# Kernel tuning notes

Hardware: AMD Instinct MI355X
Metric: run time of the kernel (lower is better)

Reference implementation:

```python
import math
import jax, jax.numpy as jnp
from jax import lax

D_MODEL = 1024
BATCH = 2
SEQ = 8192
DEPTH = 4

GRID_W = 64
CTX_LEN = 256

N_ATTN_LAYERS = (DEPTH + 1) // 2
N_SSM_LAYERS = DEPTH // 2

ATTN_WIDTH = D_MODEL // 2
HEAD_DIM = 64
N_Q_HEADS = ATTN_WIDTH // HEAD_DIM
N_KV_HEADS = 2
Q_PER_KV = N_Q_HEADS // N_KV_HEADS
KV_WIDTH = N_KV_HEADS * HEAD_DIM
Q_BLOCK = 128
ROPE_THETA = 10000.0
GMLP_WIDTH = D_MODEL // 2
GMLP_CHUNK = 128
GMLP_GROUPS = 4
GMLP_GROUP_DIM = GMLP_WIDTH // GMLP_GROUPS
MIX_IN = ATTN_WIDTH + 2 * KV_WIDTH + 2 * GMLP_WIDTH
MIX_OUT = ATTN_WIDTH + GMLP_WIDTH
SSM_INNER = 2 * D_MODEL
SSM_HEAD_DIM = 64
SSM_HEADS = SSM_INNER // SSM_HEAD_DIM
SSM_GROUPS = 4
SSM_STATE = 128
SSM_CONV = 3
SSM_CHUNK = 128
SSM_BC_WIDTH = SSM_GROUPS * SSM_STATE
SSM_CONV_DIM = SSM_INNER + 2 * SSM_BC_WIDTH
SSM_IN = SSM_INNER + SSM_CONV_DIM + 2 * SSM_HEADS
FFN_HIDDEN = -(-8 * D_MODEL // (3 * 256)) * 256
NORM_EPS = 1e-6


def rms_norm(x, g):
    xf = x.astype(jnp.float32)
    y = xf * lax.rsqrt(jnp.mean(xf * xf, axis=-1, keepdims=True) + NORM_EPS)
    return (y * g.astype(jnp.float32)).astype(x.dtype)


def adaln(cond, w, b):
    return jnp.split(jax.nn.silu(cond) @ w + b, 6, axis=-1)


def modulate(h, shift, scale):
    return h * (1 + scale) + shift


def axial_rope_tables(rows):
    t = jnp.arange(rows * GRID_W)
    row = (t // GRID_W).astype(jnp.float32)
    col = (t % GRID_W).astype(jnp.float32)
    n_freq = HEAD_DIM // 4
    inv = ROPE_THETA ** (-jnp.arange(n_freq, dtype=jnp.float32) / n_freq)
    ang = jnp.concatenate([row[:, None] * inv, col[:, None] * inv], axis=-1)
    return jnp.cos(ang), jnp.sin(ang)


def apply_rope(x, cos, sin):
    half = HEAD_DIM // 2
    x1 = x[..., :half].astype(jnp.float32)
    x2 = x[..., half:].astype(jnp.float32)
    cs = cos[None, :, None, :]
    sn = sin[None, :, None, :]
    return jnp.concatenate([x1 * cs - x2 * sn, x2 * cs + x1 * sn], axis=-1).astype(x.dtype)


def gqa_attend(q, k, v):
    s = jnp.einsum("bqkgd,btkd->bkgqt", q, k).astype(jnp.float32) * (HEAD_DIM ** -0.5)
    p = jax.nn.softmax(s, axis=-1).astype(v.dtype)
    return jnp.einsum("bkgqt,btkd->bqkgd", p, v)


def latent_attention(q, k, v, k_ctx, v_ctx):
    b, s = q.shape[:2]
    k_all = jnp.concatenate([k_ctx, k], axis=1)
    v_all = jnp.concatenate([v_ctx, v], axis=1)
    qb = q.reshape(b, s // Q_BLOCK, Q_BLOCK, N_KV_HEADS, Q_PER_KV, HEAD_DIM).transpose(1, 0, 2, 3, 4, 5)
    o = lax.map(lambda qi: gqa_attend(qi, k_all, v_all), qb)
    return o.transpose(1, 0, 2, 3, 4, 5).reshape(b, s, ATTN_WIDTH)


def spatial_gating(u, v, norm_g, w_s, b_s):
    b, l, _ = u.shape
    vn = rms_norm(v.reshape(b, l, GMLP_GROUPS, GMLP_GROUP_DIM), norm_g.reshape(GMLP_GROUPS, GMLP_GROUP_DIM))
    vc = vn.reshape(b, l // GMLP_CHUNK, GMLP_CHUNK, GMLP_GROUPS, GMLP_GROUP_DIM)
    s = jnp.einsum("gpq,bnqgc->bnpgc", w_s, vc) + b_s.T[None, None, :, :, None]
    return u * s.reshape(b, l, GMLP_WIDTH)


def attn_gmlp_mixer(hx, hc, w_in, w_out, q_g, k_g, sgu_g, sgu_w, sgu_b, cos, sin):
    def project(h):
        b, l = h.shape[:2]
        p = h @ w_in
        q, k, v, gm = jnp.split(p, [ATTN_WIDTH, ATTN_WIDTH + KV_WIDTH, ATTN_WIDTH + 2 * KV_WIDTH], axis=-1)
        q = rms_norm(q.reshape(b, l, N_Q_HEADS, HEAD_DIM), q_g)
        k = rms_norm(k.reshape(b, l, N_KV_HEADS, HEAD_DIM), k_g)
        v = v.reshape(b, l, N_KV_HEADS, HEAD_DIM)
        gu, gv = jnp.split(jax.nn.gelu(gm), 2, axis=-1)
        return q, k, v, gu, gv

    b, l = hx.shape[:2]
    lc = hc.shape[1]
    qx, kx, vx, ux, gx = project(hx)
    qc, kc, vc, uc, gc = project(hc)
    qx = apply_rope(qx, cos, sin)
    kx = apply_rope(kx, cos, sin)
    att_x = latent_attention(qx.reshape(b, l, N_KV_HEADS, Q_PER_KV, HEAD_DIM), kx, vx, kc, vc)
    att_c = gqa_attend(qc.reshape(b, lc, N_KV_HEADS, Q_PER_KV, HEAD_DIM), kc, vc).reshape(b, lc, ATTN_WIDTH)
    sg_x = spatial_gating(ux, gx, sgu_g, sgu_w, sgu_b)
    sg_c = spatial_gating(uc, gc, sgu_g, sgu_w, sgu_b)
    out_x = jnp.concatenate([att_x, sg_x], axis=-1) @ w_out
    out_c = jnp.concatenate([att_c, sg_c], axis=-1) @ w_out
    return out_x, out_c


def depthwise_conv(x, w, b):
    k = w.shape[0]
    y = lax.conv_general_dilated(x, w[:, None, :].astype(x.dtype), window_strides=(1,),
                                 padding=[((k - 1) // 2, k // 2)],
                                 dimension_numbers=("NWC", "WIO", "NWC"),
                                 feature_group_count=x.shape[-1])
    return y + b


def ssd_scan(x, dt, a, bm, cm, h0):
    b, l, h, p = x.shape
    g, n = bm.shape[2], bm.shape[3]
    r = h // g
    nc = l // SSM_CHUNK
    L = SSM_CHUNK
    xd = (x * dt[..., None]).reshape(b, nc, L, g, r, p)
    da = (dt * a).reshape(b, nc, L, g, r).transpose(0, 3, 4, 1, 2)
    bc = bm.reshape(b, nc, L, g, n)
    cc = cm.reshape(b, nc, L, g, n)
    a_cs = jnp.cumsum(da, axis=-1)
    lower = jnp.tril(jnp.ones((L, L), dtype=bool))
    seg = jnp.where(lower, a_cs[..., :, None] - a_cs[..., None, :], -jnp.inf)
    decay_in = jnp.exp(seg)
    cb = jnp.einsum("bclgn,bcsgn->bgcls", cc, bc)
    y_diag = jnp.einsum("bgcls,bgrcls,bcsgrp->bclgrp", cb, decay_in, xd)
    decay_to_end = jnp.exp(a_cs[..., -1:] - a_cs)
    chunk_states = jnp.einsum("bcsgn,bgrcs,bcsgrp->cbgrpn", bc, decay_to_end, xd)
    chunk_decay = jnp.exp(a_cs[..., -1]).transpose(3, 0, 1, 2)

    def step(state, inp):
        s_c, dec = inp
        return state * dec[..., None, None] + s_c, state

    h_final, h_start = lax.scan(step, h0.reshape(b, g, r, p, n), (chunk_states, chunk_decay))
    y_off = jnp.einsum("bclgn,cbgrpn,bgrcl->bclgrp", cc, h_start, jnp.exp(a_cs))
    y = (y_diag + y_off).reshape(b, l, h, p)
    return y, h_final.reshape(b, h, p, n)


def maybe_flip(t, rev):
    return jnp.flip(t, axis=1) if rev else t


def ssd_mixer(hx, hc, w_in, conv_w, conv_b, dt_bias, a_log, d_skip, norm_g, w_out):
    a = -jnp.exp(a_log.astype(jnp.float32))

    def prep(h):
        b, l = h.shape[:2]
        p = h @ w_in
        z, xbc, dt = jnp.split(p, [SSM_INNER, SSM_INNER + SSM_CONV_DIM], axis=-1)
        xbc = jax.nn.silu(depthwise_conv(xbc, conv_w, conv_b))
        xs, bm, cm = jnp.split(xbc, [SSM_INNER, SSM_INNER + SSM_BC_WIDTH], axis=-1)
        xs = xs.reshape(b, l, SSM_HEADS, SSM_HEAD_DIM).astype(jnp.float32)
        bm = bm.reshape(b, l, SSM_GROUPS, SSM_STATE).astype(jnp.float32)
        cm = cm.reshape(b, l, SSM_GROUPS, SSM_STATE).astype(jnp.float32)
        dt = jax.nn.softplus(dt.astype(jnp.float32).reshape(b, l, 2, SSM_HEADS) + dt_bias.astype(jnp.float32))
        return z, xs, bm, cm, dt

    zx, xx, bx, cx, dtx = prep(hx)
    zc, xc, bc, cc, dtc = prep(hc)
    b = hx.shape[0]
    d = d_skip.astype(jnp.float32)[:, None]
    y_x = d * xx
    y_c = d * xc
    for direction in range(2):
        rev = direction == 1
        h0 = jnp.zeros((b, SSM_HEADS, SSM_HEAD_DIM, SSM_STATE), jnp.float32)
        yc_d, hc_d = ssd_scan(maybe_flip(xc, rev), maybe_flip(dtc[:, :, direction], rev), a[direction],
                              maybe_flip(bc, rev), maybe_flip(cc, rev), h0)
        yx_d, _ = ssd_scan(maybe_flip(xx, rev), maybe_flip(dtx[:, :, direction], rev), a[direction],
                           maybe_flip(bx, rev), maybe_flip(cx, rev), hc_d)
        y_c = y_c + maybe_flip(yc_d, rev)
        y_x = y_x + maybe_flip(yx_d, rev)

    def finish(y, z):
        b_, l_ = z.shape[:2]
        y = y.reshape(b_, l_, SSM_INNER) * jax.nn.silu(z.astype(jnp.float32))
        y = rms_norm(y.reshape(b_, l_, SSM_GROUPS, SSM_INNER // SSM_GROUPS),
                     norm_g.reshape(SSM_GROUPS, SSM_INNER // SSM_GROUPS)).reshape(b_, l_, SSM_INNER)
        return y.astype(z.dtype) @ w_out

    return finish(y_x, zx), finish(y_c, zc)


def swiglu(h, w_in, w_out):
    g, u = jnp.split(h @ w_in, 2, axis=-1)
    return (jax.nn.silu(g) * u) @ w_out


def setup_inputs(seed: int = 0) -> dict:
    key = jax.random.key(seed)
    ks = jax.random.split(key, 28)
    f32 = jnp.float32

    def nrm(k, shape, fan_in):
        return jax.random.normal(k, shape, f32) * fan_in ** -0.5

    def gain(k, shape):
        return 1.0 + 0.05 * jax.random.normal(k, shape, f32)

    dt0 = jnp.exp(jax.random.uniform(ks[22], (N_SSM_LAYERS, 2, SSM_HEADS), f32, math.log(1e-3), math.log(1e-1)))
    return {
        "x": jax.random.normal(ks[0], (BATCH, SEQ, D_MODEL), f32),
        "c": jax.random.normal(ks[1], (BATCH, D_MODEL), f32),
        "ctx": jax.random.normal(ks[2], (BATCH, CTX_LEN, D_MODEL), f32),
        "c_ctx": jax.random.normal(ks[3], (D_MODEL,), f32),
        "ada_w": nrm(ks[4], (DEPTH, D_MODEL, 6 * D_MODEL), D_MODEL),
        "ada_b": 0.02 * jax.random.normal(ks[5], (DEPTH, 6 * D_MODEL), f32),
        "norm1_g": gain(ks[6], (DEPTH, D_MODEL)),
        "norm2_g": gain(ks[7], (DEPTH, D_MODEL)),
        "ffn_w_in": nrm(ks[8], (DEPTH, D_MODEL, 2 * FFN_HIDDEN), D_MODEL),
        "ffn_w_out": nrm(ks[9], (DEPTH, FFN_HIDDEN, D_MODEL), FFN_HIDDEN),
        "mix_w_in": nrm(ks[10], (N_ATTN_LAYERS, D_MODEL, MIX_IN), D_MODEL),
        "mix_w_out": nrm(ks[11], (N_ATTN_LAYERS, MIX_OUT, D_MODEL), MIX_OUT),
        "q_norm_g": gain(ks[12], (N_ATTN_LAYERS, HEAD_DIM)),
        "k_norm_g": gain(ks[13], (N_ATTN_LAYERS, HEAD_DIM)),
        "sgu_norm_g": gain(ks[14], (N_ATTN_LAYERS, GMLP_WIDTH)),
        "sgu_w": nrm(ks[15], (N_ATTN_LAYERS, GMLP_GROUPS, GMLP_CHUNK, GMLP_CHUNK), GMLP_CHUNK),
        "sgu_b": gain(ks[16], (N_ATTN_LAYERS, GMLP_GROUPS, GMLP_CHUNK)),
        "ssm_w_in": nrm(ks[17], (N_SSM_LAYERS, D_MODEL, SSM_IN), D_MODEL),
        "ssm_conv_w": nrm(ks[18], (N_SSM_LAYERS, SSM_CONV, SSM_CONV_DIM), SSM_CONV),
        "ssm_conv_b": 0.02 * jax.random.normal(ks[19], (N_SSM_LAYERS, SSM_CONV_DIM), f32),
        "ssm_dt_bias": dt0 + jnp.log(-jnp.expm1(-dt0)),
        "ssm_a_log": jnp.log(jax.random.uniform(ks[20], (N_SSM_LAYERS, 2, SSM_HEADS), f32, 1.0, 16.0)),
        "ssm_d": gain(ks[21], (N_SSM_LAYERS, SSM_HEADS)),
        "ssm_norm_g": gain(ks[23], (N_SSM_LAYERS, SSM_INNER)),
        "ssm_w_out": nrm(ks[24], (N_SSM_LAYERS, SSM_INNER, D_MODEL), SSM_INNER),
    }


# ... rest of the reference not shown
```

## Files before the change

### kernel.hip

```cpp
#include <hip/hip_runtime.h>
#include <hip/hip_cooperative_groups.h>
#include <cstdio>
#include <cstdint>
namespace cg = cooperative_groups;

typedef unsigned short bf16_t;
typedef short bf16x8 __attribute__((ext_vector_type(8)));
typedef short bf16x4 __attribute__((ext_vector_type(4)));
typedef float f32x4 __attribute__((ext_vector_type(4)));
typedef unsigned u32x4 __attribute__((ext_vector_type(4)));
typedef unsigned u32x2 __attribute__((ext_vector_type(2)));

constexpr int D = 1024, NB = 2, SEQ = 8192, CTX = 256;
constexpr int ML = NB * SEQ;
constexpr int MC = NB * CTX;
constexpr int MT = ML + MC;
constexpr int TALL = CTX + SEQ;
constexpr int FFH = 2816;
constexpr int MIXIN = 1792;
constexpr int SSMIN = 5184, SSMIN_PAD = 5248;
constexpr int SSI = 2048;
constexpr float EPS = 1e-6f;
constexpr float QSCALE = 0.125f * 1.4426950408889634f;

constexpr size_t MB = 1024 * 1024;
constexpr size_t WS_MOD = 0;
constexpr size_t WS_ROPE = 1 * MB;
constexpr size_t WS_XCTX = 3 * MB;
constexpr size_t WS_SGW = 5 * MB + 512 * 1024;
constexpr size_t WS_BAR = 7 * MB;
constexpr size_t WS_WT = 8 * MB;
constexpr size_t WT_FFNIN = 0;
constexpr size_t WT_FFNOUT = WT_FFNIN + (size_t)5632 * 1024 * 2;
constexpr size_t WT_MIXIN = WT_FFNOUT + (size_t)1024 * 2816 * 2;
constexpr size_t WT_MIXOUT = WT_MIXIN + (size_t)SSMIN_PAD * 1024 * 2;
constexpr size_t WT_END = WT_MIXOUT + (size_t)1024 * 2048 * 2;
constexpr size_t WS_R0 = WS_WT + ((WT_END + MB - 1) / MB) * MB;
constexpr size_t SZ_XBC = (size_t)MT * 3072 * 2;
constexpr size_t SZ_HN = (size_t)MT * 1024 * 2;
constexpr size_t WS_XBC = WS_R0;
constexpr size_t WS_HN = WS_XBC + SZ_XBC;
constexpr size_t WS_YF = WS_XBC;
constexpr size_t WS_YB = WS_YF + (size_t)MT * 2048 * 2;
constexpr size_t WS_R1 = WS_HN + SZ_HN;
constexpr size_t WS_Z = WS_R1;
constexpr size_t WS_XT = WS_Z + (size_t)MT * 2048 * 2;
constexpr size_t WS_BN = WS_XT + (size_t)MT * 2048 * 2;
constexpr size_t WS_CN = WS_BN + (size_t)MT * 512 * 2;
constexpr size_t WS_BT = WS_CN + (size_t)MT * 512 * 2;
constexpr size_t WS_DT = WS_BT + (size_t)MT * 512 * 2;
constexpr size_t WS_END_ODD = WS_DT + (size_t)MT * 64 * 4;
constexpr size_t WS_Q = WS_R1;
constexpr size_t WS_K = WS_Q + (size_t)MT * 512 * 2;
constexpr size_t WS_VT = WS_K + (size_t)MT * 128 * 2;
constexpr size_t WS_U = WS_VT + (size_t)MT * 128 * 2;
constexpr size_t WS_GVT = WS_U + (size_t)MT * 512 * 2;
constexpr size_t WS_AS = WS_GVT + (size_t)MT * 512 * 2;
constexpr size_t WS_HID = WS_R1;
constexpr size_t WS_TOTAL = WS_END_ODD;
static_assert(WS_TOTAL < (size_t)400 * MB, "workspace too large");
static_assert(WS_AS + (size_t)MT * 1024 * 2 <= WS_END_ODD, "even buffers fit");
static_assert(WS_HID + (size_t)MT * FFH * 2 <= WS_END_ODD, "hid fits");

// ... 182 lines not shown
        for (int j = 0; j < 4; ++j)
#pragma unroll
            for (int i = 0; i < MI; ++i) acc[i][j + 4] = mfma16(wb[j], __builtin_bit_cast(bf16x8, ra[i][0]), acc[i][j + 4]);
        __builtin_amdgcn_sched_barrier(0);
#pragma unroll
        for (int i = 0; i < MI; ++i) ra[i][0] = *(const u32x4*)(ap + (size_t)i * ASI + ka);
#pragma unroll
        for (int j = 0; j < 4; ++j) wb[j] = lds16(wr + ((j + 4) * 16) * GST + 32);
        __builtin_amdgcn_sched_barrier(0);
#pragma unroll
        for (int j = 0; j < 4; ++j)
#pragma unroll
            for (int i = 0; i < MI; ++i) acc[i][j] = mfma16(wa[j], __builtin_bit_cast(bf16x8, ra[i][1]), acc[i][j]);
        __builtin_amdgcn_sched_barrier(0);
#pragma unroll
        for (int j = 0; j < 4; ++j)
#pragma unroll
            for (int i = 0; i < MI; ++i) acc[i][j + 4] = mfma16(wb[j], __builtin_bit_cast(bf16x8, ra[i][1]), acc[i][j + 4]);
        __builtin_amdgcn_s_setprio(0);
        __builtin_amdgcn_sched_barrier(0);
#pragma unroll
        for (int i = 0; i < MI; ++i) ra[i][1] = *(const u32x4*)(ap + (size_t)i * ASI + ka + ASK);
    }
}

template <int MI>
__device__ __forceinline__ void epi_resid(CParams& p, int m0, int n0, const f32x4 (&acc)[MI][8], const float* gate  ) {
    const int lane = tid_() & 63, wave = tid_() >> 6, l16 = lane & 15, quad = lane >> 4;
#pragma unroll
    for (int i = 0; i < MI; ++i) {
        const int row = m0 + wave * 16 * MI + i * 16 + l16;
        float* xr = xrow(p, row);
        const float* g = gate + (size_t)seg_of(row) * 6144;
#pragma unroll
        for (int j = 0; j < 8; ++j) {
            const int col = n0 + j * 16 + quad * 4;
            const f32x4 gv = *(const f32x4*)(g + col);
            f32x4 xv = *(f32x4*)(xr + col);
            xv += gv * acc[i][j];
            *(f32x4*)(xr + col) = xv;
        }
    }
}

template <int MI>
__device__ __forceinline__ void epi_swiglu(CParams& p, int m0, int n0, const f32x4 (&acc)[MI][8]) {
    const int lane = tid_() & 63, wave = tid_() >> 6, l16 = lane & 15, quad = lane >> 4;
    bf16_t* hid = (bf16_t*)(p.ws + WS_HID);
#pragma unroll
    for (int i = 0; i < MI; ++i) {
        const int row = m0 + wave * 16 * MI + i * 16 + l16;
#pragma unroll
        for (int jj = 0; jj < 4; ++jj) {
            const f32x4 g = acc[i][2 * jj], u = acc[i][2 * jj + 1];
            const int hc = (n0 >> 1) + jj * 16 + quad * 4;
            const size_t off = ((size_t)(row >> 4) * (FFH / 32) + (hc >> 5)) * 512 + ((row & 15) + 16 * ((hc & 31) >> 3)) * 8 + (hc & 7);
            st4bf(hid + off, siluf(g[0]) * u[0], siluf(g[1]) * u[1], siluf(g[2]) * u[2], siluf(g[3]) * u[3]);
        }
    }
}

template <int MI>
__device__ __forceinline__ void epi_mixin(CParams& p, int j2, int m0, int tn, f32x4 (&acc)[MI][8]) {
    const int lane = tid_() & 63, wave = tid_() >> 6, l16 = lane & 15, quad = lane >> 4;
    if (tn < 5) {
        const float* gsrc = (tn < 4 ? p.q_norm_g : p.k_norm_g) + j2 * 64;
        const float* cosT = (const float*)(p.ws + WS_ROPE);
        const float* sinT = cosT + 8192 * 32;
#pragma unroll
        for (int i = 0; i < MI; ++i) {
            const int row = m0 + wave * 16 * MI + i * 16 + l16;
#pragma unroll
            for (int hh = 0; hh < 2; ++hh) {
                float ss = 0.f;
// ... 93 lines not shown
template <int MI>
__device__ __forceinline__ void epi_ssmin(CParams& p, int j2, int m0, int tn, const f32x4 (&acc)[MI][8]) {
    const int lane = tid_() & 63, wave = tid_() >> 6, l16 = lane & 15, quad = lane >> 4;
#pragma unroll
    for (int i = 0; i < MI; ++i) {
        const int row = m0 + wave * 16 * MI + i * 16 + l16;
        if (tn < 16) {
            bf16_t* z = (bf16_t*)(p.ws + WS_Z);
#pragma unroll
            for (int j = 0; j < 8; ++j) { const f32x4 v = acc[i][j]; st4bf(z + frag_off(row, tn * 128 + j * 16 + quad * 4, 2048), siluf(v[0]), siluf(v[1]), siluf(v[2]), siluf(v[3])); }
        } else if (tn < 40) {
            bf16_t* xb = (bf16_t*)(p.ws + WS_XBC) + (size_t)row * 3072 + (tn - 16) * 128;
#pragma unroll
            for (int j = 0; j < 8; ++j) { const f32x4 v = acc[i][j]; st4bf(xb + j * 16 + quad * 4, v[0], v[1], v[2], v[3]); }
        } else {
            float* dt = (float*)(p.ws + WS_DT) + (size_t)row * 64;
            const float* bias = p.ssm_dt_bias + j2 * 64;
#pragma unroll
            for (int j = 0; j < 4; ++j) {
                const int c = j * 16 + quad * 4;
                const f32x4 v = acc[i][j];
                f32x4 o;
                o[0] = softplusf(v[0] + bias[c + 0]); o[1] = softplusf(v[1] + bias[c + 1]);
                o[2] = softplusf(v[2] + bias[c + 2]); o[3] = softplusf(v[3] + bias[c + 3]);
                *(f32x4*)(dt + c) = o;
            }
        }
    }
}

enum { G_MIXIN = 0, G_MIXOUT, G_SSMIN, G_SSMOUT, G_FFNIN, G_FFNOUT };

template <int KIND>
__device__ void gemm_phase(CParams& p, int layer, bf16_t* smem) {
    const int j2 = layer >> 1;
    constexpr int lda = (KIND == G_SSMOUT) ? 2048 : (KIND == G_FFNOUT) ? FFH : 1024;
    constexpr int K = lda, ldw = K;
    constexpr int N = (KIND == G_MIXIN) ? MIXIN : (KIND == G_SSMIN) ? SSMIN_PAD : (KIND == G_FFNIN) ? 2 * FFH : 1024;
    constexpr size_t aoff = (KIND == G_MIXOUT) ? WS_AS : (KIND == G_SSMOUT) ? WS_YF : (KIND == G_FFNOUT) ? WS_HID : WS_HN;
    constexpr size_t woff = (KIND == G_MIXIN || KIND == G_SSMIN) ? WT_MIXIN : (KIND == G_MIXOUT || KIND == G_SSMOUT) ? WT_MIXOUT : (KIND == G_FFNIN) ? WT_FFNIN : WT_FFNOUT;
    const bf16_t* A = (const bf16_t*)(p.ws + aoff);
    const bf16_t* W = (const bf16_t*)(p.ws + WS_WT + woff);
    constexpr int MI = (KIND == G_MIXIN) ? 2 : 4;
    constexpr int FRAG = 1;
    constexpr int nN = N >> 7, nM = MT / (64 * MI);
    const float* mod = (const float*)(p.ws + WS_MOD) + (size_t)layer * 3 * 6144;
    bf16_t* sW = smem;
    if (N == 1024) {
        const int nlat = (ML / 256) * 8, nctx = layer == 3 ? 0 : (MC / 64) * 8;
        const float* gate = mod + (KIND == G_FFNOUT ? 5 : 2) * 1024;
        for (int t = blockIdx.x; t < nlat + nctx; t += gridDim.x) {
            if (t < nlat) {
                const int u = (gridDim.x == 512) ? ((t & 7) * 64 + (t >> 3)) : t;
                const int tm = u >> 3, tn = u & 7;
                f32x4 acc[4][8];
                gemm_tile<4, lda, ldw, K, FRAG>(A + (size_t)tm * 256 * lda, W + (size_t)tn * 128 * ldw, acc, sW);
                epi_resid<4>(p, tm * 256, tn * 128, acc, gate);
            } else {
                const int u = t - nlat, tm = u >> 3, tn = u & 7;
                f32x4 acc[1][8];
                gemm_tile<1, lda, ldw, K, FRAG>(A + (size_t)(ML + tm * 64) * lda, W + (size_t)tn * 128 * ldw, acc, sW);
                epi_resid<1>(p, ML + tm * 64, tn * 128, acc, gate);
            }
        }
        return;
    }
    constexpr int T = nM * nN, share = (T + 7) / 8, nsc = (nN + 7) / 8;
    const int xcd = blockIdx.x & 7, slot = blockIdx.x >> 3, nslot = gridDim.x >> 3;
    for (int li = slot; li < share; li += nslot) {
        const int u = xcd * share + li;
        if (u >= T) break;
        int sc = u / (nM * 8); if (sc > nsc - 1) sc = nsc - 1;
        const int rem = u - sc * nM * 8, wd = (sc == nsc - 1) ? (nN - 8 * sc) : 8;
        const int tm = rem / wd, tn = sc * 8 + rem - tm * wd;
        f32x4 acc[MI][8];
        gemm_tile<MI, lda, ldw, K, FRAG>(A + (size_t)tm * (64 * MI) * lda, W + (size_t)tn * 128 * ldw, acc, sW);
        if (KIND == G_MIXIN) epi_mixin<MI>(p, j2, tm * (64 * MI), tn, acc);
        else if (KIND == G_SSMIN) epi_ssmin<MI>(p, j2, tm * (64 * MI), tn, acc);
        else if (KIND == G_FFNIN) epi_swiglu<MI>(p, tm * (64 * MI), tn * 128, acc);
    }
}

__device__ void norm_phase(CParams& p, int layer, int which) {
    const int lane = tid_() & 63, wave = tid_() >> 6, l16 = lane & 15, quad = lane >> 4;
    const float* g = (which ? p.norm2_g : p.norm1_g) + layer * 1024;
    const float* mod = (const float*)(p.ws + WS_MOD) + (size_t)layer * 3 * 6144;
    bf16_t* hn = (bf16_t*)(p.ws + WS_HN);
    for (int tr = blockIdx.x * 4 + wave; tr < MT / 16; tr += gridDim.x * 4) {
        const int row0 = tr * 16;
        float myr = 0.f;
#pragma unroll 4
        for (int r = 0; r < 16; ++r) {
            const float* xr = xrow(p, row0 + r);
            float ss = 0.f;
#pragma unroll
            for (int i = 0; i < 4; ++i) { const f32x4 v = *(const f32x4*)(xr + i * 256 + lane * 4); ss += v[0] * v[0] + v[1] * v[1] + v[2] * v[2] + v[3] * v[3]; }
#pragma unroll
            for (int o = 1; o < 64; o <<= 1) ss += __shfl_xor(ss, o);
            const float rs = rsqrtf(ss * (1.f / 1024.f) + EPS);
            myr = (l16 == r) ? rs : myr;
        }
        const float* m = mod + (size_t)seg_of(row0) * 6144 + (which ? 3 * 1024 : 0);
        const float* xr = xrow(p, row0 + l16) + quad * 8;
        bf16_t* dst = hn + (size_t)tr * 32 * 512 + lane * 8;
#pragma unroll 4
        for (int kb = 0; kb < 32; ++kb) {
            const int col = kb * 32 + quad * 8;
            const f32x4 v0 = *(const f32x4*)(xr + kb * 32), v1 = *(const f32x4*)(xr + kb * 32 + 4);
            const f32x4 g0 = *(const f32x4*)(g + col), g1 = *(const f32x4*)(g + col + 4);
            const f32x4 sh0 = *(const f32x4*)(m + col), sh1 = *(const f32x4*)(m + col + 4);
            const f32x4 sc0 = *(const f32x4*)(m + 1024 + col), sc1 = *(const f32x4*)(m + 1024 + col + 4);
            const f32x4 y0 = (v0 * myr * g0) * (sc0 + 1.f) + sh0, y1 = (v1 * myr * g1) * (sc1 + 1.f) + sh1;
            u32x4 o; o.x = pack2(y0[0], y0[1]); o.y = pack2(y0[2], y0[3]); o.z = pack2(y1[0], y1[1]); o.w = pack2(y1[2], y1[3]);
            *(u32x4*)(dst + (size_t)kb * 512) = o;
        }
    }
}

__device__ void convert_wt(const float* __restrict__ W, int K, int N, bf16_t* __restrict__ Wt, int mode, float* tile) {
    const int tid = tid_();
    const int nKt = K >> 6, nNt = N >> 6;
    for (int t = blockIdx.x; t < nKt * nNt; t += gridDim.x) {
        const int kt = t / nNt, nt = t - kt * nNt;
        lds_sync();
#pragma unroll
        for (int i = 0; i < 16; ++i) {
            const int kk = (tid >> 6) + i * 4, nn = tid & 63;
            tile[kk * 65 + nn] = W[(size_t)(kt * 64 + kk) * N + nt * 64 + nn];
        }
        lds_sync();
        {
            const int nn = tid >> 2, kq = (tid & 3) * 16;
            const int n = nt * 64 + nn;
            int dr = n;
            if (mode == 1) { const int hm = n < FFH ? n : n - FFH; dr = (hm >> 4) * 32 + (hm & 15) + (n < FFH ? 0 : 16); }
            u32x4 o0, o1;
            o0.x = pack2(tile[(kq + 0) * 65 + nn], tile[(kq + 1) * 65 + nn]); o0.y = pack2(tile[(kq + 2) * 65 + nn], tile[(kq + 3) * 65 + nn]);
            o0.z = pack2(tile[(kq + 4) * 65 + nn], tile[(kq + 5) * 65 + nn]); o0.w = pack2(tile[(kq + 6) * 65 + nn], tile[(kq + 7) * 65 + nn]);
            o1.x = pack2(tile[(kq + 8) * 65 + nn], tile[(kq + 9) * 65 + nn]); o1.y = pack2(tile[(kq + 10) * 65 + nn], tile[(kq + 11) * 65 + nn]);
            o1.z = pack2(tile[(kq + 12) * 65 + nn], tile[(kq + 13) * 65 + nn]); o1.w = pack2(tile[(kq + 14) * 65 + nn], tile[(kq + 15) * 65 + nn]);
            bf16_t* dst = Wt + (size_t)dr * K + kt * 64 + kq;
            *(u32x4*)dst = o0; *(u32x4*)(dst + 8) = o1;
        }
    }
}

__device__ void convert_layer_weights(CParams& p, int layer, float* tile) {
    unsigned char* wt = p.ws + WS_WT;
    const int j2 = layer >> 1;
    convert_wt(p.ffn_w_in + (size_t)layer * 1024 * 2 * FFH, 1024, 2 * FFH, (bf16_t*)(wt + WT_FFNIN), 1, tile);
    convert_wt(p.ffn_w_out + (size_t)layer * FFH * 1024, FFH, 1024, (bf16_t*)(wt + WT_FFNOUT), 0, tile);
    if ((layer & 1) == 0) {
        convert_wt(p.mix_w_in + (size_t)j2 * 1024 * MIXIN, 1024, MIXIN, (bf16_t*)(wt + WT_MIXIN), 0, tile);
        convert_wt(p.mix_w_out + (size_t)j2 * 1024 * 1024, 1024, 1024, (bf16_t*)(wt + WT_MIXOUT), 0, tile);
    } else {
        convert_wt(p.ssm_w_in + (size_t)j2 * 1024 * SSMIN, 1024, SSMIN, (bf16_t*)(wt + WT_MIXIN), 0, tile);
        convert_wt(p.ssm_w_out + (size_t)j2 * SSI * 1024, SSI, 1024, (bf16_t*)(wt + WT_MIXOUT), 0, tile);
        bf16_t* padp = (bf16_t*)(wt + WT_MIXIN) + (size_t)SSMIN * 1024;
        for (int i = blockIdx.x * 256 + tid_(); i < (SSMIN_PAD - SSMIN) * 1024; i += gridDim.x * 256) padp[i] = 0;
    }
}

__device__ void prologue(CParams& p, float* smf) {
    const int tid = tid_();
    const size_t gtid = (size_t)blockIdx.x * 256 + tid, gsz = (size_t)gridDim.x * 256;
    {
        const f32x4* s = (const f32x4*)p.x; f32x4* d = (f32x4*)p.out;
        for (size_t i = gtid; i < (size_t)ML * D / 4; i += gsz) d[i] = s[i];
        const f32x4* s2 = (const f32x4*)p.ctx; f32x4* d2 = (f32x4*)(p.ws + WS_XCTX);
        for (size_t i = gtid; i < (size_t)MC * D / 4; i += gsz) d2[i] = s2[i];
    }
    {
        float* cosT = (float*)(p.ws + WS_ROPE); float* sinT = cosT + 8192 * 32;
        for (size_t i = gtid; i < (size_t)8192 * 32; i += gsz) {
            const int s = (int)(i >> 5), j = (int)(i & 31), f = j & 15;
            const float inv = powf(10000.f, -(float)f / 16.f);
            const float pos = (float)(j < 16 ? (s >> 6) : (s & 63));
            const float ang = pos * inv;
            cosT[i] = cosf(ang); sinT[i] = sinf(ang);
        }
    }
    {
        bf16_t* sgw = (bf16_t*)(p.ws + WS_SGW);
        for (size_t i = gtid; i < (size_t)2 * 4 * 128 * 128; i += gsz) sgw[i] = f2bf(p.sgu_w[i]);
    }
    {
        float* sc = smf;
        float* red = smf + 3 * 1024;
        lds_sync();
        for (int i = tid; i < 3 * 1024; i += 256) {
            const int sgi = i >> 10, k = i & 1023;
            const float v = sgi < 2 ? p.c[sgi * 1024 + k] : p.c_ctx[k];
            sc[i] = siluf(v);
        }
        lds_sync();
        float* mod = (float*)(p.ws + WS_MOD);
        const int cl = tid & 63, kg = tid >> 6;
        for (int wi = blockIdx.x; wi < 4 * 96; wi += gridDim.x) {
            const int layer = wi / 96, cb = wi - layer * 96;
            const float* w = p.ada_w + (size_t)layer * 1024 * 6144 + cb * 64 + cl;
            float s0 = 0.f, s1 = 0.f, s2 = 0.f;
            for (int k = kg * 256; k < kg * 256 + 256; ++k) {
                const float wv = w[(size_t)k * 6144];
// ... 90 lines not shown
#pragma unroll
            for (int i = 0; i < 2; ++i) {
#pragma unroll
                for (int tt = 0; tt < 4; ++tt) {
#pragma unroll
                    for (int r = 0; r < 4; ++r) s[tt][i][r] = __builtin_amdgcn_exp2f(s[tt][i][r]);
                }
#pragma unroll
                for (int ksp = 0; ksp < 2; ++ksp) pf[ksp][ih * 2 + i] = pack8(s[2 * ksp][i], s[2 * ksp + 1][i]);
            }
        }
#pragma unroll
        for (int ksp = 0; ksp < 2; ++ksp)
#pragma unroll
            for (int d = 0; d < 5; ++d) {
                const bf16_t* vp = sV + (d * 16 + l16) * GST + ksp * 32 + quad * 4;
                const bf16x8 vf = lds8x2(vp, vp + 16);
#pragma unroll
                for (int i = 0; i < 4; ++i) o[d][i] = mfma16(vf, pf[ksp][i], o[d][i]);
            }
    }
    bf16_t* as = (bf16_t*)(p.ws + WS_AS);
#pragma unroll
    for (int i = 0; i < 4; ++i) {
        const float l = __shfl(o[4][i][0], l16);
        const float inv = 1.f / l;
        const int row = q0row + wave * 64 + i * 16 + l16;
#pragma unroll
        for (int d = 0; d < 4; ++d)
            st4bf(as + frag_off(row, h * 64 + d * 16 + quad * 4, 1024), o[d][i][0] * inv, o[d][i][1] * inv, o[d][i][2] * inv, o[d][i][3] * inv);
    }
}

__device__ void sg_item(CParams& p, int j2, int chunk, int g, bf16_t* smem) {
    const int lane = tid_() & 63, wave = tid_() >> 6, l16 = lane & 15, quad = lane >> 4;
    const bf16_t* A = (const bf16_t*)(p.ws + WS_SGW) + (size_t)(j2 * 4 + g) * 128 * 128;
    const bf16_t* W = (const bf16_t*)(p.ws + WS_GVT) + ((size_t)chunk * 512 + g * 128) * 128;
    f32x4 acc[2][8];
    gemm_tile<2, 128, 128, 128>(A, W, acc, smem);
    const bf16_t* u = (const bf16_t*)(p.ws + WS_U);
    bf16_t* as = (bf16_t*)(p.ws + WS_AS);
    const float* bs = p.sgu_b + (size_t)(j2 * 4 + g) * 128;
#pragma unroll
    for (int i = 0; i < 2; ++i) {
        const int pt = wave * 32 + i * 16 + l16;
        const int row = chunk * 128 + pt;
        const float bias = bs[pt];
#pragma unroll
        for (int j = 0; j < 8; ++j) {
            const int c = g * 128 + j * 16 + quad * 4;
            const u32x2 uw = *(const u32x2*)(u + (size_t)row * 512 + c);
            const float u0 = __uint_as_float(uw.x << 16), u1 = __uint_as_float(uw.x & 0xffff0000u);
            const float u2 = __uint_as_float(uw.y << 16), u3 = __uint_as_float(uw.y & 0xffff0000u);
            const f32x4 v = acc[i][j];
            st4bf(as + frag_off(row, 512 + c, 1024), u0 * (v[0] + bias), u1 * (v[1] + bias), u2 * (v[2] + bias), u3 * (v[3] + bias));
        }
    }
}

__device__ void attn_sg_phase(CParams& p, int layer, bf16_t* smem) {
    const int j2 = layer >> 1;
    const int nA = NB * 8 * 32, nS = (MT / 128) * 4, nC = NB * 8;
    for (int t = blockIdx.x; t < nA + nS + nC; t += gridDim.x) {
        if (t < nA) {
            const int xcd = t & 7, li = t >> 3;
            const int bh = xcd * 2 + (li >> 5), qb = li & 31;
            attn_item(p, j2, bh >> 3, bh & 7, (bh >> 3) * SEQ + qb * 256, TALL, smem);
        } else if (t < nA + nS) {
            const int u = t - nA;
            sg_item(p, j2, u >> 2, u & 3, smem);
        } else {
            const int u = t - nA - nS;
            const int h = u & 7, b = u >> 3;
            attn_item(p, j2, b, h, ML + b * CTX, CTX, smem);
        }
    }
}

__device__ void conv_phase(CParams& p, int layer, float* smf) {
    const int j2 = layer >> 1, tid = tid_();
    const bf16_t* xbc = (const bf16_t*)(p.ws + WS_XBC);
    bf16_t* XT = (bf16_t*)(p.ws + WS_XT); bf16_t* Bn = (bf16_t*)(p.ws + WS_BN); bf16_t* Cn = (bf16_t*)(p.ws + WS_CN); bf16_t* BT = (bf16_t*)(p.ws + WS_BT);
    const float* cw = p.ssm_conv_w + (size_t)j2 * 3 * 3072;
    const float* cb = p.ssm_conv_b + (size_t)j2 * 3072;
    float* sin_ = smf;
    float* sout = smf + 66 * 65;
    const int nCt = 3072 / 64, nRt = MT / 64;
    for (int t = blockIdx.x; t < nCt * nRt; t += gridDim.x) {
        const int rt = t / nCt, ct = t - rt * nCt;
        const int r0 = rt * 64, c0 = ct * 64;
        const bool first = r0 < ML ? ((r0 & (SEQ - 1)) == 0) : (((r0 - ML) & (CTX - 1)) == 0);
        const bool last = r0 < ML ? (((r0 + 64) & (SEQ - 1)) == 0) : ((((r0 + 64) - ML) & (CTX - 1)) == 0);
        lds_sync();
        for (int e = tid; e < 66 * 8; e += 256) {
            const int rr = e >> 3, c8 = (e & 7) * 8;
            const int row = r0 - 1 + rr;
            u32x4 v = (u32x4){0u, 0u, 0u, 0u};
            if (!((rr == 0 && first) || (rr == 65 && last))) v = *(const u32x4*)(xbc + (size_t)row * 3072 + c0 + c8);
            float* d = sin_ + rr * 65 + c8;
            d[0] = __uint_as_float(v.x << 16); d[1] = __uint_as_float(v.x & 0xffff0000u);
            d[2] = __uint_as_float(v.y << 16); d[3] = __uint_as_float(v.y & 0xffff0000u);
            d[4] = __uint_as_float(v.z << 16); d[5] = __uint_as_float(v.z & 0xffff0000u);
            d[6] = __uint_as_float(v.w << 16); d[7] = __uint_as_float(v.w & 0xffff0000u);
        }
        lds_sync();
        {
            const int c = tid & 63;
            const float w0 = cw[c0 + c], w1 = cw[3072 + c0 + c], w2 = cw[2 * 3072 + c0 + c], bb = cb[c0 + c];
#pragma unroll
            for (int k = 0; k < 16; ++k) {
                const int tt = (tid >> 6) + k * 4;
                const float v = w0 * sin_[tt * 65 + c] + w1 * sin_[(tt + 1) * 65 + c] + w2 * sin_[(tt + 2) * 65 + c] + bb;
// ... 2 lines not shown
        }
        lds_sync();
        const int q = tid >> 2, e16 = (tid & 3) * 16;
        if (c0 >= 2048) {
            u32x4 o0, o1;
            o0.x = pack2(sout[(e16 + 0) * 65 + q], sout[(e16 + 1) * 65 + q]); o0.y = pack2(sout[(e16 + 2) * 65 + q], sout[(e16 + 3) * 65 + q]);
            o0.z = pack2(sout[(e16 + 4) * 65 + q], sout[(e16 + 5) * 65 + q]); o0.w = pack2(sout[(e16 + 6) * 65 + q], sout[(e16 + 7) * 65 + q]);
            o1.x = pack2(sout[(e16 + 8) * 65 + q], sout[(e16 + 9) * 65 + q]); o1.y = pack2(sout[(e16 + 10) * 65 + q], sout[(e16 + 11) * 65 + q]);
            o1.z = pack2(sout[(e16 + 12) * 65 + q], sout[(e16 + 13) * 65 + q]); o1.w = pack2(sout[(e16 + 14) * 65 + q], sout[(e16 + 15) * 65 + q]);
            if (c0 < 2560) {
                bf16_t* dst = Bn + (c0 - 2048) + (size_t)(r0 + q) * 512 + e16;
                *(u32x4*)dst = o0; *(u32x4*)(dst + 8) = o1;
            } else {
                *(u32x4*)(Cn + frag_off(r0 + q, c0 - 2560 + e16, 512)) = o0;
                *(u32x4*)(Cn + frag_off(r0 + q, c0 - 2560 + e16 + 8, 512)) = o1;
            }
        }
        if (c0 < 2560) {
            const float* sp = sout + q * 65 + e16;
            u32x4 o0, o1;
            o0.x = pack2(sp[0], sp[1]); o0.y = pack2(sp[2], sp[3]); o0.z = pack2(sp[4], sp[5]); o0.w = pack2(sp[6], sp[7]);
            o1.x = pack2(sp[8], sp[9]); o1.y = pack2(sp[10], sp[11]); o1.z = pack2(sp[12], sp[13]); o1.w = pack2(sp[14], sp[15]);
            if (c0 < 2048) {
                bf16_t* dst = XT + (size_t)(c0 + q) * MT + r0 + e16;
                *(u32x4*)dst = o0; *(u32x4*)(dst + 8) = o1;
            } else {
                *(u32x4*)(BT + frag_off(c0 - 2048 + q, r0 + e16, MT)) = o0;
                *(u32x4*)(BT + frag_off(c0 - 2048 + q, r0 + e16 + 8, MT)) = o1;
            }
        }
    }
}

__device__ void ssd_diag_item(CParams& p, int j2, int row0, int h, bf16_t* smem) {
    const int tid = tid_(), lane = tid & 63, wave = tid >> 6, l16 = lane & 15, quad = lane >> 4;
    const int g = h >> 3;
    bf16_t* sB = smem;
    bf16_t* sX = sB + 128 * SST;
    float* sda = (float*)(sX + 64 * SST);
    float* sPf = sda + 256;
    float* sRb = sPf + 128;
    float* sdtf = sRb + 128;
    float* sdtb = sdtf + 128;
    const bf16_t* XT = (const bf16_t*)(p.ws + WS_XT) + (size_t)(h * 64) * MT;
    const bf16_t* Bn = (const bf16_t*)(p.ws + WS_BN) + g * 128;
    const bf16_t* Cn = (const bf16_t*)(p.ws + WS_CN) + (size_t)(g * 4) * 512;
    const float* DT = (const float*)(p.ws + WS_DT);
    bf16_t* Y = (bf16_t*)(p.ws + WS_YF);
    const float af = -expf(p.ssm_a_log[(j2 * 2 + 0) * 32 + h]);
    const float ab = -expf(p.ssm_a_log[(j2 * 2 + 1) * 32 + h]);
    const float dsk = p.ssm_d[j2 * 32 + h];
    lds_sync();
#pragma unroll
    for (int i = 0; i < 8; ++i) {
        const int c = tid + i * 256, r = c >> 4, kc = (c & 15) * 8;
        *(u32x4*)(sB + r * SST + kc) = *(const u32x4*)(Bn + (size_t)(row0 + r) * 512 + kc);
    }
#pragma unroll
    for (int i = 0; i < 4; ++i) {
        const int c = tid + i * 256, r = c >> 4, kc = (c & 15) * 8;
        *(u32x4*)(sX + r * SST + kc) = *(const u32x4*)(XT + (size_t)r * MT + row0 + kc);
    }
    {
        const int d = wave >> 1;
        const float d0 = DT[(size_t)(row0 + lane) * 64 + d * 32 + h], d1 = DT[(size_t)(row0 + 64 + lane) * 64 + d * 32 + h];
        const float aa = d ? ab : af;
        const f32x2 sc2 = scan128(d0 * aa, d1 * aa, lane, d);
// ... 37 lines not shown
#pragma unroll
            for (int s2 = 0; s2 < 2; ++s2)
#pragma unroll
                for (int r = 0; r < 4; ++r) {
                    const int s = sp * 32 + s2 * 16 + quad * 4 + r;
                    const float arg = s < l ? (pfl[i] - sPf[s]) : (rbl[i] - sRb[s]);
                    float coef = __expf(fminf(arg, 0.f)) * (s < l ? sdtf[s] : sdtb[s]);
                    if (s == l) coef = sdtf[s] + sdtb[s];
                    gt[s2][i][r] *= coef;
                }
            mf[i] = pack8(gt[0][i], gt[1][i]);
        }
#pragma unroll
        for (int pt = 0; pt < 4; ++pt) {
            const bf16_t* xp = sX + (pt * 16 + l16) * SST + sp * 32 + quad * 4;
            const bf16x8 xf = lds8x2(xp, xp + 16);
#pragma unroll
            for (int i = 0; i < 2; ++i) y[pt][i] = mfma16(xf, mf[i], y[pt][i]);
        }
    }
#pragma unroll
    for (int i = 0; i < 2; ++i) {
        const int l = wave * 32 + i * 16 + l16;
#pragma unroll
        for (int pt = 0; pt < 4; ++pt) {
            f32x4 v = y[pt][i];
#pragma unroll
            for (int r = 0; r < 4; ++r) v[r] += dsk * bf2f(sX[(pt * 16 + quad * 4 + r) * SST + l]);
            st4bf(Y + frag_off(row0 + l, h * 64 + pt * 16 + quad * 4, 2048), v[0], v[1], v[2], v[3]);
        }
    }
}

__device__ void ssd_diag_phase(CParams& p, int layer, bf16_t* smem) {
    const int j2 = layer >> 1;
    for (int t = blockIdx.x; t < (MT / 128) * 32; t += gridDim.x) {
        const int h = t & 31, chunk = t >> 5;
        ssd_diag_item(p, j2, chunk * 128, h, smem);
    }
}

struct SsdPre { u32x4 xq; u32x4 bt[2][4]; u32x4 cf[2][4]; u32x2 yold[2]; float dt0, dt1; };

__device__ __forceinline__ int ssd_row0(int b, int dir, int cc) {
    if (cc < 2) { const int ci = dir ? 1 - cc : cc; return ML + b * CTX + ci * 128; }
    const int k = cc - 2; const int ci = dir ? 63 - k : k; return b * SEQ + ci * 128;
}

__device__ __forceinline__ void ssd_scan_item(CParams& p, int j2, int b, int dir, int h, int pq, bf16_t* smem) {
    const int tid = tid_(), lane = tid & 63, wave = tid >> 6, l16 = lane & 15, quad = lane >> 4;
    const int g = h >> 3;
    bf16_t* sX = smem;
    bf16_t* sH = sX + 16 * SST;
    float* seacs = (float*)(sH + 16 * SST);
    float* sw = seacs + 128;
    float* sdec = sw + 128;
    const bf16_t* XT = (const bf16_t*)(p.ws + WS_XT) + (size_t)(h * 64 + pq * 16 + (tid >> 4)) * MT + (tid & 15) * 8;
    const bf16_t* Cn = (const bf16_t*)(p.ws + WS_CN) + ((size_t)(wave * 2) * 16 + g * 4) * 512 + lane * 8;
    const bf16_t* BT = (const bf16_t*)(p.ws + WS_BT) + (size_t)(g * 8 + wave * 2) * (MT / 32) * 512 + lane * 8;
    const float* DT = (const float*)(p.ws + WS_DT) + dir * 32 + h;
    bf16_t* Y = (bf16_t*)(p.ws + (dir ? WS_YB : WS_YF)) + frag_off(wave * 32 + l16, h * 64 + pq * 16 + quad * 4, 2048);
    const float a = -expf(p.ssm_a_log[(j2 * 2 + dir) * 32 + h]);
    f32x4 st[2];
    st[0] = (f32x4){0.f, 0.f, 0.f, 0.f}; st[1] = (f32x4){0.f, 0.f, 0.f, 0.f};
    SsdPre S0, S1;
    auto load_small = [&](SsdPre& S, int r) __attribute__((always_inline)) {
        S.xq = *(const u32x4*)(XT + r);
// ... 51 lines not shown
            const float o0 = __uint_as_float(S.yold[i].x << 16), o1 = __uint_as_float(S.yold[i].x & 0xffff0000u);
            const float o2 = __uint_as_float(S.yold[i].y << 16), o3 = __uint_as_float(S.yold[i].y & 0xffff0000u);
            st4bf(Y + (size_t)((row0 >> 4) + i) * (64 * 512), yo[i][0] * e + o0, yo[i][1] * e + o1, yo[i][2] * e + o2, yo[i][3] * e + o3);
        }
        __builtin_amdgcn_sched_barrier(0);
        load_yold(S, row2);
        {
            const float dec = sdec[0];
            st[0] *= dec; st[1] *= dec;
#pragma unroll
            for (int ks = 0; ks < 4; ++ks) {
                const f32x4 w0 = *(const f32x4*)(sw + ks * 32 + quad * 8), w1 = *(const f32x4*)(sw + ks * 32 + quad * 8 + 4);
                const u32x4 raw = *(const u32x4*)(sX + l16 * SST + ks * 32 + quad * 8);
                u32x4 xs;
                xs.x = pack2(__uint_as_float(raw.x << 16) * w0[0], __uint_as_float(raw.x & 0xffff0000u) * w0[1]);
                xs.y = pack2(__uint_as_float(raw.y << 16) * w0[2], __uint_as_float(raw.y & 0xffff0000u) * w0[3]);
                xs.z = pack2(__uint_as_float(raw.z << 16) * w1[0], __uint_as_float(raw.z & 0xffff0000u) * w1[1]);
                xs.w = pack2(__uint_as_float(raw.w << 16) * w1[2], __uint_as_float(raw.w & 0xffff0000u) * w1[3]);
                const bf16x8 xbf = __builtin_bit_cast(bf16x8, xs);
#pragma unroll
                for (int nt = 0; nt < 2; ++nt) st[nt] = mfma16(__builtin_bit_cast(bf16x8, S.bt[nt][ks]), xbf, st[nt]);
            }
        }
        __builtin_amdgcn_sched_barrier(0);
        load_bt(S, row2);
    };
#pragma unroll 1
    for (int cc = 0; cc < 66; cc += 2) {
        body(S0, cc);
        body(S1, cc + 1);
    }
}

__device__ void ssd_scan_phase(CParams& p, int layer, bf16_t* smem) {
    const int j2 = layer >> 1;
    for (int t = blockIdx.x; t < NB * 2 * 32 * 4; t += gridDim.x) {
        const int xcd = t & 7, li = t >> 3, gi = xcd * 2 + (li >> 5);
        const int pq = li & 3, h = (gi & 3) * 8 + ((li & 31) >> 2), dir = (gi >> 2) & 1, b = gi >> 3;
        ssd_scan_item(p, j2, b, dir, h, pq, smem);
    }
}

__device__ void finish_phase(CParams& p, int layer) {
    const int j2 = layer >> 1, lane = tid_() & 63, wave = tid_() >> 6, quad = lane >> 4;
    bf16_t* yf = (bf16_t*)(p.ws + WS_YF); const bf16_t* yb = (const bf16_t*)(p.ws + WS_YB); const bf16_t* z = (const bf16_t*)(p.ws + WS_Z);
    const float* gn = p.ssm_norm_g + (size_t)j2 * 2048;
    for (int tr = blockIdx.x * 4 + wave; tr < MT / 16; tr += gridDim.x * 4) {
        const size_t base = (size_t)tr * 64 * 512 + lane * 8;
#pragma unroll 1
        for (int g = 0; g < 4; ++g) {
            float ss = 0.f;
#pragma unroll 4
            for (int kk = 0; kk < 16; ++kk) {
                const size_t off = base + (size_t)(g * 16 + kk) * 512;
                const u32x4 a = *(const u32x4*)(yf + off), bq = *(const u32x4*)(yb + off), zq = *(const u32x4*)(z + off);
                const unsigned aw[4] = {a.x, a.y, a.z, a.w}, bw[4] = {bq.x, bq.y, bq.z, bq.w}, zw[4] = {zq.x, zq.y, zq.z, zq.w};
#pragma unroll
                for (int k = 0; k < 4; ++k) {
                    const float v0 = (__uint_as_float(aw[k] << 16) + __uint_as_float(bw[k] << 16)) * __uint_as_float(zw[k] << 16);
                    const float v1 = (__uint_as_float(aw[k] & 0xffff0000u) + __uint_as_float(bw[k] & 0xffff0000u)) * __uint_as_float(zw[k] & 0xffff0000u);
                    ss += v0 * v0 + v1 * v1;
                }
            }
            ss += __shfl_xor(ss, 16); ss += __shfl_xor(ss, 32);
            const float rstd = rsqrtf(ss * (1.f / 512.f) + EPS);
#pragma unroll 4
            for (int kk = 0; kk < 16; ++kk) {
                const size_t off = base + (size_t)(g * 16 + kk) * 512;
                const u32x4 a = *(const u32x4*)(yf + off), bq = *(const u32x4*)(yb + off), zq = *(const u32x4*)(z + off);
                const unsigned aw[4] = {a.x, a.y, a.z, a.w}, bw[4] = {bq.x, bq.y, bq.z, bq.w}, zw[4] = {zq.x, zq.y, zq.z, zq.w};
                const int col = (g * 16 + kk) * 32 + quad * 8;
                const f32x4 g0 = *(const f32x4*)(gn + col), g1 = *(const f32x4*)(gn + col + 4);
                const float gg[8] = {g0[0], g0[1], g0[2], g0[3], g1[0], g1[1], g1[2], g1[3]};
                unsigned ow[4];
#pragma unroll
                for (int k = 0; k < 4; ++k) {
// ... 78 lines not shown
```

Before: 4.793 ms.

## Fuse row sum-of-squares into residual epilogue and simplify norm phase

The residual GEMM epilogue now computes per-row partial sums of squares for each 128-column tile and writes them to a workspace buffer. The prologue seeds these partials for the initial input. The norm phase then reads the eight partials instead of re-reading full rows to compute RMS, which removes one pass over the fp32 residual stream and parallelises the norm over row-tile by column-block items. Separately, most device phase functions are marked force-inline, which may raise register pressure or code size in the persistent kernel.

```diff
diff --git a/kernel.hip b/kernel.hip
--- a/kernel.hip
+++ b/kernel.hip
@@ -29,6 +29,7 @@
 constexpr size_t WS_XCTX = 3 * MB;
 constexpr size_t WS_SGW = 5 * MB + 512 * 1024;
 constexpr size_t WS_BAR = 7 * MB;
+constexpr size_t WS_PART = 7 * MB + 64 * 1024;
 constexpr size_t WS_WT = 8 * MB;
 constexpr size_t WT_FFNIN = 0;
 constexpr size_t WT_FFNOUT = WT_FFNIN + (size_t)5632 * 1024 * 2;
@@ -277,6 +278,7 @@
         const int row = m0 + wave * 16 * MI + i * 16 + l16;
         float* xr = xrow(p, row);
         const float* g = gate + (size_t)seg_of(row) * 6144;
+        float ss = 0.f;
 #pragma unroll
         for (int j = 0; j < 8; ++j) {
             const int col = n0 + j * 16 + quad * 4;
@@ -284,7 +286,11 @@
             f32x4 xv = *(f32x4*)(xr + col);
             xv += gv * acc[i][j];
             *(f32x4*)(xr + col) = xv;
-        }
+            ss += xv[0] * xv[0] + xv[1] * xv[1] + xv[2] * xv[2] + xv[3] * xv[3];
+        }
+        ss += __shfl_xor(ss, 16); ss += __shfl_xor(ss, 32);
+        if (quad == 0) ((float*)(p.ws + WS_PART))[(size_t)row * 8 + (n0 >> 7)] = ss;
+        __builtin_amdgcn_sched_barrier(0);
     }
 }
 
@@ -444,7 +450,7 @@
 enum { G_MIXIN = 0, G_MIXOUT, G_SSMIN, G_SSMOUT, G_FFNIN, G_FFNOUT };
 
 template <int KIND>
-__device__ void gemm_phase(CParams& p, int layer, bf16_t* smem) {
+__device__ __forceinline__ void gemm_phase(CParams& p, int layer, bf16_t* smem) {
     const int j2 = layer >> 1;
     constexpr int lda = (KIND == G_SSMOUT) ? 2048 : (KIND == G_FFNOUT) ? FFH : 1024;
     constexpr int K = lda, ldw = K;
@@ -493,43 +499,30 @@
     }
 }
 
-__device__ void norm_phase(CParams& p, int layer, int which) {
+__device__ __forceinline__ void norm_phase(CParams& p, int layer, int which) {
     const int lane = tid_() & 63, wave = tid_() >> 6, l16 = lane & 15, quad = lane >> 4;
     const float* g = (which ? p.norm2_g : p.norm1_g) + layer * 1024;
     const float* mod = (const float*)(p.ws + WS_MOD) + (size_t)layer * 3 * 6144;
+    const float* part = (const float*)(p.ws + WS_PART);
     bf16_t* hn = (bf16_t*)(p.ws + WS_HN);
-    for (int tr = blockIdx.x * 4 + wave; tr < MT / 16; tr += gridDim.x * 4) {
-        const int row0 = tr * 16;
-        float myr = 0.f;
 #pragma unroll 4
-        for (int r = 0; r < 16; ++r) {
-            const float* xr = xrow(p, row0 + r);
-            float ss = 0.f;
-#pragma unroll
-            for (int i = 0; i < 4; ++i) { const f32x4 v = *(const f32x4*)(xr + i * 256 + lane * 4); ss += v[0] * v[0] + v[1] * v[1] + v[2] * v[2] + v[3] * v[3]; }
-#pragma unroll
-            for (int o = 1; o < 64; o <<= 1) ss += __shfl_xor(ss, o);
-            const float rs = rsqrtf(ss * (1.f / 1024.f) + EPS);
-            myr = (l16 == r) ? rs : myr;
-        }
-        const float* m = mod + (size_t)seg_of(row0) * 6144 + (which ? 3 * 1024 : 0);
-        const float* xr = xrow(p, row0 + l16) + quad * 8;
-        bf16_t* dst = hn + (size_t)tr * 32 * 512 + lane * 8;
-#pragma unroll 4
-        for (int kb = 0; kb < 32; ++kb) {
-            const int col = kb * 32 + quad * 8;
-            const f32x4 v0 = *(const f32x4*)(xr + kb * 32), v1 = *(const f32x4*)(xr + kb * 32 + 4);
-            const f32x4 g0 = *(const f32x4*)(g + col), g1 = *(const f32x4*)(g + col + 4);
-            const f32x4 sh0 = *(const f32x4*)(m + col), sh1 = *(const f32x4*)(m + col + 4);
-            const f32x4 sc0 = *(const f32x4*)(m + 1024 + col), sc1 = *(const f32x4*)(m + 1024 + col + 4);
-            const f32x4 y0 = (v0 * myr * g0) * (sc0 + 1.f) + sh0, y1 = (v1 * myr * g1) * (sc1 + 1.f) + sh1;
-            u32x4 o; o.x = pack2(y0[0], y0[1]); o.y = pack2(y0[2], y0[3]); o.z = pack2(y1[0], y1[1]); o.w = pack2(y1[2], y1[3]);
-            *(u32x4*)(dst + (size_t)kb * 512) = o;
-        }
-    }
-}
-
-__device__ void convert_wt(const float* __restrict__ W, int K, int N, bf16_t* __restrict__ Wt, int mode, float* tile) {
+    for (int it = blockIdx.x * 4 + wave; it < (MT / 16) * 32; it += gridDim.x * 4) {
+        const int tr = it >> 5, kb = it & 31, row = tr * 16 + l16, col = kb * 32 + quad * 8;
+        const f32x4 p0 = *(const f32x4*)(part + (size_t)row * 8), p1 = *(const f32x4*)(part + (size_t)row * 8 + 4);
+        const float rs = rsqrtf((((p0[0] + p0[1]) + (p0[2] + p0[3])) + ((p1[0] + p1[1]) + (p1[2] + p1[3]))) * (1.f / 1024.f) + EPS);
+        const float* m = mod + (size_t)seg_of(row) * 6144 + (which ? 3 * 1024 : 0);
+        const float* xr = xrow(p, row) + col;
+        const f32x4 v0 = *(const f32x4*)(xr), v1 = *(const f32x4*)(xr + 4);
+        const f32x4 g0 = *(const f32x4*)(g + col), g1 = *(const f32x4*)(g + col + 4);
+        const f32x4 sh0 = *(const f32x4*)(m + col), sh1 = *(const f32x4*)(m + col + 4);
+        const f32x4 sc0 = *(const f32x4*)(m + 1024 + col), sc1 = *(const f32x4*)(m + 1024 + col + 4);
+        const f32x4 y0 = (v0 * rs * g0) * (sc0 + 1.f) + sh0, y1 = (v1 * rs * g1) * (sc1 + 1.f) + sh1;
+        u32x4 o; o.x = pack2(y0[0], y0[1]); o.y = pack2(y0[2], y0[3]); o.z = pack2(y1[0], y1[1]); o.w = pack2(y1[2], y1[3]);
+        *(u32x4*)(hn + (size_t)it * 512 + lane * 8) = o;
+    }
+}
+
+__device__ __forceinline__ void convert_wt(const float* __restrict__ W, int K, int N, bf16_t* __restrict__ Wt, int mode, float* tile) {
     const int tid = tid_();
     const int nKt = K >> 6, nNt = N >> 6;
     for (int t = blockIdx.x; t < nKt * nNt; t += gridDim.x) {
@@ -557,7 +550,7 @@
     }
 }
 
-__device__ void convert_layer_weights(CParams& p, int layer, float* tile) {
+__device__ __forceinline__ void convert_layer_weights(CParams& p, int layer, float* tile) {
     unsigned char* wt = p.ws + WS_WT;
     const int j2 = layer >> 1;
     convert_wt(p.ffn_w_in + (size_t)layer * 1024 * 2 * FFH, 1024, 2 * FFH, (bf16_t*)(wt + WT_FFNIN), 1, tile);
@@ -573,7 +566,7 @@
     }
 }
 
-__device__ void prologue(CParams& p, float* smf) {
+__device__ __forceinline__ void prologue(CParams& p, float* smf) {
     const int tid = tid_();
     const size_t gtid = (size_t)blockIdx.x * 256 + tid, gsz = (size_t)gridDim.x * 256;
     {
@@ -581,6 +574,19 @@
         for (size_t i = gtid; i < (size_t)ML * D / 4; i += gsz) d[i] = s[i];
         const f32x4* s2 = (const f32x4*)p.ctx; f32x4* d2 = (f32x4*)(p.ws + WS_XCTX);
         for (size_t i = gtid; i < (size_t)MC * D / 4; i += gsz) d2[i] = s2[i];
+    }
+    {
+        float* part = (float*)(p.ws + WS_PART);
+        const int lane = tid & 63, wv = tid >> 6;
+        for (int row = blockIdx.x * 4 + wv; row < MT; row += gridDim.x * 4) {
+            const float* xr = row < ML ? p.x + (size_t)row * D : p.ctx + (size_t)(row - ML) * D;
+            float ss = 0.f;
+#pragma unroll
+            for (int i = 0; i < 4; ++i) { const f32x4 v = *(const f32x4*)(xr + i * 256 + lane * 4); ss += v[0] * v[0] + v[1] * v[1] + v[2] * v[2] + v[3] * v[3]; }
+#pragma unroll
+            for (int o = 1; o < 64; o <<= 1) ss += __shfl_xor(ss, o);
+            if (lane < 8) part[(size_t)row * 8 + lane] = lane == 0 ? ss : 0.f;
+        }
     }
     {
         float* cosT = (float*)(p.ws + WS_ROPE); float* sinT = cosT + 8192 * 32;
@@ -737,7 +743,7 @@
     }
 }
 
-__device__ void sg_item(CParams& p, int j2, int chunk, int g, bf16_t* smem) {
+__device__ __forceinline__ void sg_item(CParams& p, int j2, int chunk, int g, bf16_t* smem) {
     const int lane = tid_() & 63, wave = tid_() >> 6, l16 = lane & 15, quad = lane >> 4;
     const bf16_t* A = (const bf16_t*)(p.ws + WS_SGW) + (size_t)(j2 * 4 + g) * 128 * 128;
     const bf16_t* W = (const bf16_t*)(p.ws + WS_GVT) + ((size_t)chunk * 512 + g * 128) * 128;
@@ -763,7 +769,7 @@
     }
 }
 
-__device__ void attn_sg_phase(CParams& p, int layer, bf16_t* smem) {
+__device__ __forceinline__ void attn_sg_phase(CParams& p, int layer, bf16_t* smem) {
     const int j2 = layer >> 1;
     const int nA = NB * 8 * 32, nS = (MT / 128) * 4, nC = NB * 8;
     for (int t = blockIdx.x; t < nA + nS + nC; t += gridDim.x) {
@@ -782,7 +788,7 @@
     }
 }
 
-__device__ void conv_phase(CParams& p, int layer, float* smf) {
+__device__ __forceinline__ void conv_phase(CParams& p, int layer, float* smf) {
     const int j2 = layer >> 1, tid = tid_();
     const bf16_t* xbc = (const bf16_t*)(p.ws + WS_XBC);
     bf16_t* XT = (bf16_t*)(p.ws + WS_XT); bf16_t* Bn = (bf16_t*)(p.ws + WS_BN); bf16_t* Cn = (bf16_t*)(p.ws + WS_CN); bf16_t* BT = (bf16_t*)(p.ws + WS_BT);
@@ -851,7 +857,7 @@
     }
 }
 
-__device__ void ssd_diag_item(CParams& p, int j2, int row0, int h, bf16_t* smem) {
+__device__ __forceinline__ void ssd_diag_item(CParams& p, int j2, int row0, int h, bf16_t* smem) {
     const int tid = tid_(), lane = tid & 63, wave = tid >> 6, l16 = lane & 15, quad = lane >> 4;
     const int g = h >> 3;
     bf16_t* sB = smem;
@@ -955,7 +961,7 @@
     }
 }
 
-__device__ void ssd_diag_phase(CParams& p, int layer, bf16_t* smem) {
+__device__ __forceinline__ void ssd_diag_phase(CParams& p, int layer, bf16_t* smem) {
     const int j2 = layer >> 1;
     for (int t = blockIdx.x; t < (MT / 128) * 32; t += gridDim.x) {
         const int h = t & 31, chunk = t >> 5;
@@ -1073,7 +1079,7 @@
     }
 }
 
-__device__ void ssd_scan_phase(CParams& p, int layer, bf16_t* smem) {
+__device__ __forceinline__ void ssd_scan_phase(CParams& p, int layer, bf16_t* smem) {
     const int j2 = layer >> 1;
     for (int t = blockIdx.x; t < NB * 2 * 32 * 4; t += gridDim.x) {
         const int xcd = t & 7, li = t >> 3, gi = xcd * 2 + (li >> 5);
@@ -1082,7 +1088,7 @@
     }
 }
 
-__device__ void finish_phase(CParams& p, int layer) {
+__device__ __forceinline__ void finish_phase(CParams& p, int layer) {
     const int j2 = layer >> 1, lane = tid_() & 63, wave = tid_() >> 6, quad = lane >> 4;
     bf16_t* yf = (bf16_t*)(p.ws + WS_YF); const bf16_t* yb = (const bf16_t*)(p.ws + WS_YB); const bf16_t* z = (const bf16_t*)(p.ws + WS_Z);
     const float* gn = p.ssm_norm_g + (size_t)j2 * 2048;
```

Result: faster. 4.578 ms (-4.5%).
